# Kernel tuning notes

Measured on AMD Instinct MI355X. Metric: run time of the kernel, lower is better.

Reference implementation:

```python
import jax, jax.numpy as jnp
from jax import lax

D_MODEL = 1024
BATCH = 2
SEQ = 8192
DEPTH = 2

GRID_W = 64
CTX_LEN = 256
HEAD_DIM = 64
N_HEADS_A = 8
N_KV_A = 2
N_HEADS_B = 8
N_HEADS_C = 8
N_KV_C = 2
MIX_WIDTH = HEAD_DIM * (N_HEADS_A + N_HEADS_B + N_HEADS_C)
Q_BLOCK = 128
NB_ROWS = 8
NB_COLS = 16
WINDOW = 128
ROPE_THETA = 10000.0
EPS = 1e-6
IN_SIZES = (
    N_HEADS_A * HEAD_DIM, N_KV_A * HEAD_DIM, N_KV_A * HEAD_DIM,
    N_HEADS_B * HEAD_DIM, N_HEADS_B * HEAD_DIM, N_HEADS_B * HEAD_DIM,
    N_HEADS_C * HEAD_DIM, N_KV_C * HEAD_DIM, N_KV_C * HEAD_DIM,
    MIX_WIDTH,
)
IN_WIDTH = sum(IN_SIZES)


def rmsnorm(x, w):
    xf = x.astype(jnp.float32)
    y = xf * lax.rsqrt(jnp.mean(xf * xf, axis=-1, keepdims=True) + EPS)
    return y.astype(x.dtype) * w


def softmax_f32(s, dtype):
    return jax.nn.softmax(s.astype(jnp.float32), axis=-1).astype(dtype)


def heads(z, h):
    return z.reshape(z.shape[:-1] + (h, HEAD_DIM))


def split_cols(z):
    outs, off = [], 0
    for sz in IN_SIZES:
        outs.append(z[..., off:off + sz])
        off += sz
    return outs


def axial_rope(n, dtype):
    t = jnp.arange(n, dtype=jnp.int32)
    rows = (t // GRID_W).astype(jnp.float32)
    cols = (t % GRID_W).astype(jnp.float32)
    n_freq = HEAD_DIM // 4
    freq = ROPE_THETA ** (-jnp.arange(n_freq, dtype=jnp.float32) / n_freq)
    ang = jnp.concatenate([rows[:, None] * freq, cols[:, None] * freq], axis=-1)
    return jnp.cos(ang).astype(dtype), jnp.sin(ang).astype(dtype)


def apply_rope(x, cos, sin):
    x1, x2 = jnp.split(x, 2, axis=-1)
    c = cos[None, :, None, :]
    s = sin[None, :, None, :]
    return jnp.concatenate([x1 * c - x2 * s, x1 * s + x2 * c], axis=-1)


def global_gqa(q, k, v, qc, kc, vc, cos, sin, qn, kn, need_ctx):
    B, N = q.shape[0], q.shape[1]
    C = qc.shape[1]
    G = N_HEADS_A // N_KV_A
    scale = HEAD_DIM ** -0.5
    q = apply_rope(rmsnorm(heads(q, N_HEADS_A), qn), cos, sin) * scale
    k = apply_rope(rmsnorm(heads(k, N_KV_A), kn), cos, sin)
    v = heads(v, N_KV_A)
    qc = rmsnorm(heads(qc, N_HEADS_A), qn) * scale
    kc = rmsnorm(heads(kc, N_KV_A), kn)
    vc = heads(vc, N_KV_A)
    k_all = jnp.concatenate([k, kc], axis=1)
    v_all = jnp.concatenate([v, vc], axis=1)
    nblk = N // Q_BLOCK
    qb = q.reshape(B, nblk, Q_BLOCK, N_KV_A, G, HEAD_DIM).transpose(1, 0, 2, 3, 4, 5)

    def block(qi):
        s = jnp.einsum('bqhgd,bkhd->bhgqk', qi, k_all)
        p = softmax_f32(s, v_all.dtype)
        return jnp.einsum('bhgqk,bkhd->bqhgd', p, v_all)

    y = lax.map(block, qb).transpose(1, 0, 2, 3, 4, 5).reshape(B, N, N_HEADS_A * HEAD_DIM)
    yc = None
    if need_ctx:
        qcg = qc.reshape(B, C, N_KV_A, G, HEAD_DIM)
        p = softmax_f32(jnp.einsum('bqhgd,bkhd->bhgqk', qcg, kc), vc.dtype)
        yc = jnp.einsum('bhgqk,bkhd->bqhgd', p, vc).reshape(B, C, N_HEADS_A * HEAD_DIM)
    return y, yc


def neighbourhood_attn(q, k, v, qc, kc, vc, rpb, need_ctx):
    B, N = q.shape[0], q.shape[1]
    C = qc.shape[1]
    H = N_HEADS_B
    scale = HEAD_DIM ** -0.5
    rows = N // GRID_W
    kh = min(NB_ROWS, rows)
    kw = NB_COLS
    t = jnp.arange(N, dtype=jnp.int32)
    r = t // GRID_W
    col = t % GRID_W
    rs = jnp.clip(r - kh // 2, 0, rows - kh)
    cs = jnp.clip(col - kw // 2, 0, GRID_W - kw)
    key_r = rs[:, None, None] + jnp.arange(kh, dtype=jnp.int32)[None, :, None]
    key_c = cs[:, None, None] + jnp.arange(kw, dtype=jnp.int32)[None, None, :]
    idx = (key_r * GRID_W + key_c).reshape(N, kh * kw)
    rel = ((key_r - r[:, None, None] + NB_ROWS - 1) * (2 * NB_COLS - 1)
           + (key_c - col[:, None, None] + NB_COLS - 1)).reshape(N, kh * kw)
    rpb_flat = rpb.reshape(H, -1)
    q = heads(q, H) * scale
    k = heads(k, H)
    v = heads(v, H)
    qc = heads(qc, H) * scale
    kc = heads(kc, H)
    vc = heads(vc, H)
    nblk = N // Q_BLOCK
    kn = kh * kw
    xs = (q.reshape(B, nblk, Q_BLOCK, H, HEAD_DIM).transpose(1, 0, 2, 3, 4),
          idx.reshape(nblk, Q_BLOCK, kn), rel.reshape(nblk, Q_BLOCK, kn))

    def block(args):
        qi, ii, ri = args
        kg = jnp.take(k, ii, axis=1)
        vg = jnp.take(v, ii, axis=1)
        s_nb = jnp.einsum('bqhd,bqkhd->bhqk', qi, kg) + jnp.take(rpb_flat, ri, axis=1)[None]
        s_ctx = jnp.einsum('bqhd,bchd->bhqc', qi, kc)
        p = softmax_f32(jnp.concatenate([s_nb, s_ctx], axis=-1), v.dtype)
        return (jnp.einsum('bhqk,bqkhd->bqhd', p[..., :kn], vg)
                + jnp.einsum('bhqc,bchd->bqhd', p[..., kn:], vc))

    y = lax.map(block, xs).transpose(1, 0, 2, 3, 4).reshape(B, N, H * HEAD_DIM)
    yc = None
    if need_ctx:
        p = softmax_f32(jnp.einsum('bqhd,bchd->bhqc', qc, kc), vc.dtype)
        yc = jnp.einsum('bhqc,bchd->bqhd', p, vc).reshape(B, C, H * HEAD_DIM)
    return y, yc


def window_gqa(q, k, v, qc, kc, vc, cos, sin, sink, need_ctx):
    B, N = q.shape[0], q.shape[1]
    C = qc.shape[1]
    G = N_HEADS_C // N_KV_C
    scale = HEAD_DIM ** -0.5
    q = (apply_rope(heads(q, N_HEADS_C), cos, sin) * scale).reshape(B, N, N_KV_C, G, HEAD_DIM)
    k = apply_rope(heads(k, N_KV_C), cos, sin)
    v = heads(v, N_KV_C)
    qc = (heads(qc, N_HEADS_C) * scale).reshape(B, C, N_KV_C, G, HEAD_DIM)
    kc = heads(kc, N_KV_C)
    vc = heads(vc, N_KV_C)
    pad = ((0, 0), (WINDOW, WINDOW), (0, 0), (0, 0))
    kp = jnp.pad(k, pad)
    vp = jnp.pad(v, pad)
    span = Q_BLOCK + 2 * WINDOW
    sink_l = sink.astype(jnp.float32).reshape(N_KV_C, G)
    neg = jnp.finfo(jnp.float32).min
    nblk = N // Q_BLOCK
    qs = q.reshape(B, nblk, Q_BLOCK, N_KV_C, G, HEAD_DIM).transpose(1, 0, 2, 3, 4, 5)

    def block(args):
        i, qi = args
        start = i * Q_BLOCK
        kb = lax.dynamic_slice_in_dim(kp, start, span, axis=1)
        vb = lax.dynamic_slice_in_dim(vp, start, span, axis=1)
        qpos = start + jnp.arange(Q_BLOCK, dtype=jnp.int32)
        kpos = start - WINDOW + jnp.arange(span, dtype=jnp.int32)
        valid = (jnp.abs(qpos[:, None] - kpos[None, :]) <= WINDOW) & (kpos >= 0)[None, :] & (kpos < N)[None, :]
        s = jnp.where(valid, jnp.einsum('bqhgd,bkhd->bhgqk', qi, kb).astype(jnp.float32), neg)
        s_ctx = jnp.einsum('bqhgd,bkhd->bhgqk', qi, kc).astype(jnp.float32)
        s_sink = jnp.broadcast_to(sink_l[None, :, :, None, None], s.shape[:-1] + (1,))
        p = softmax_f32(jnp.concatenate([s, s_ctx, s_sink], axis=-1), v.dtype)
        return (jnp.einsum('bhgqk,bkhd->bqhgd', p[..., :span], vb)
                + jnp.einsum('bhgqk,bkhd->bqhgd', p[..., span:span + C], vc))

    y = lax.map(block, (jnp.arange(nblk, dtype=jnp.int32), qs))
    y = y.transpose(1, 0, 2, 3, 4, 5).reshape(B, N, N_HEADS_C * HEAD_DIM)
    yc = None
    if need_ctx:
        s = jnp.einsum('bqhgd,bkhd->bhgqk', qc, kc).astype(jnp.float32)
        s_sink = jnp.broadcast_to(sink_l[None, :, :, None, None], s.shape[:-1] + (1,))
        p = softmax_f32(jnp.concatenate([s, s_sink], axis=-1), vc.dtype)
        yc = jnp.einsum('bhgqk,bkhd->bqhgd', p[..., :C], vc).reshape(B, C, N_HEADS_C * HEAD_DIM)
    return y, yc


def layer(x, cx, c_silu, cctx_silu, norm_w, ada_w, ada_b, w_in, w_out, qn, kn, rpb, sink, cos, sin, need_ctx):
    mod = c_silu @ ada_w + ada_b
    mod_c = cctx_silu @ ada_w + ada_b
    shift, scale, gate = jnp.split(mod, 3, axis=-1)
    shift_c, scale_c, gate_c = jnp.split(mod_c, 3, axis=-1)
    hx = rmsnorm(x, norm_w) * (1 + scale[:, None, :]) + shift[:, None, :]
    hc = rmsnorm(cx, norm_w) * (1 + scale_c) + shift_c
    px = split_cols(hx @ w_in)
    pc = split_cols(hc @ w_in)
    ya, yca = global_gqa(px[0], px[1], px[2], pc[0], pc[1], pc[2], cos, sin, qn, kn, need_ctx)
    yb, ycb = neighbourhood_attn(px[3], px[4], px[5], pc[3], pc[4], pc[5], rpb, need_ctx)
    yc_, ycc = window_gqa(px[6], px[7], px[8], pc[6], pc[7], pc[8], cos, sin, sink, need_ctx)
    ux = jnp.concatenate([ya, yb, yc_], axis=-1) * jax.nn.silu(px[9])
    x = x + gate[:, None, :] * (ux @ w_out)
    if need_ctx:
        uc = jnp.concatenate([yca, ycb, ycc], axis=-1) * jax.nn.silu(pc[9])
        cx = cx + gate_c * (uc @ w_out)
    return x, cx


def setup_inputs(seed: int = 0) -> dict:
    key = jax.random.key(seed)
    ks = jax.random.split(key, 14)
    f32 = jnp.float32
    n_rel = (2 * NB_ROWS - 1, 2 * NB_COLS - 1)
    return {
        "x": jax.random.normal(ks[0], (BATCH, SEQ, D_MODEL), f32),
        "c": jax.random.normal(ks[1], (BATCH, D_MODEL), f32),
        "ctx": jax.random.normal(ks[2], (BATCH, CTX_LEN, D_MODEL), f32),
        "c_ctx": jax.random.normal(ks[3], (D_MODEL,), f32),
        "norm_w": 1.0 + 0.05 * jax.random.normal(ks[4], (DEPTH, D_MODEL), f32),
        "ada_w": jax.random.normal(ks[5], (DEPTH, D_MODEL, 3 * D_MODEL), f32) * D_MODEL ** -0.5,
        "ada_b": 0.02 * jax.random.normal(ks[6], (DEPTH, 3 * D_MODEL), f32),
        "w_in": jax.random.normal(ks[7], (DEPTH, D_MODEL, IN_WIDTH), f32) * D_MODEL ** -0.5,
        "w_out": jax.random.normal(ks[8], (DEPTH, MIX_WIDTH, D_MODEL), f32) * MIX_WIDTH ** -0.5,
        "q_norm_a": 1.0 + 0.05 * jax.random.normal(ks[9], (DEPTH, HEAD_DIM), f32),
        "k_norm_a": 1.0 + 0.05 * jax.random.normal(ks[10], (DEPTH, HEAD_DIM), f32),
        "rpb_b": 0.1 * jax.random.normal(ks[11], (DEPTH, N_HEADS_B) + n_rel, f32),
        "sink_c": 0.5 * jax.random.normal(ks[12], (DEPTH, N_HEADS_C), f32),
        "final_norm_w": 1.0 + 0.05 * jax.random.normal(ks[13], (D_MODEL,), f32),
    }


def reference(x, c, ctx, c_ctx, norm_w, ada_w, ada_b, w_in, w_out, q_norm_a, k_norm_a, rpb_b, sink_c, final_norm_w):
    n_tok = x.shape[1]
    cos, sin = axial_rope(n_tok, x.dtype)
    c_silu = jax.nn.silu(c)
    cctx_silu = jax.nn.silu(c_ctx)
    cx = ctx
    for l in range(DEPTH):
        x, cx = layer(x, cx, c_silu, cctx_silu, norm_w[l], ada_w[l], ada_b[l], w_in[l], w_out[l],
                      q_norm_a[l], k_norm_a[l], rpb_b[l], sink_c[l], cos, sin, l < DEPTH - 1)
    return rmsnorm(x, final_norm_w)
```

## Files before the change

### kernel.hip

```cpp
#include <hip/hip_runtime.h>
#include <cstdint>
#include <cstdio>

typedef unsigned short bf16_t;
typedef short bf16x8 __attribute__((ext_vector_type(8)));
typedef float f32x4 __attribute__((ext_vector_type(4)));
typedef unsigned u32x4 __attribute__((ext_vector_type(4)));
#define GAS __attribute__((address_space(1)))
#define LAS __attribute__((address_space(3)))

constexpr int DM = 1024, NB = 2, SEQ = 8192, CTX = 256;
constexpr int ML = NB * SEQ;
constexpr int MT = ML + NB * CTX;
constexpr int NIN = 4608, MIX = 1536;
constexpr int C_QA = 0, C_KA = 512, C_VA = 640, C_QB = 768, C_KB = 1280, C_VB = 1792, C_QC = 2304, C_KC = 2816, C_VC = 2944, C_G = 3072;
constexpr float LOG2E = 1.4426950408889634f;
constexpr float QSCALE = 0.125f * LOG2E;
constexpr float EPS = 1e-6f;
constexpr int NWAVES = 8, NTHREADS = 512;
#ifndef MK_PER_PHASE
#define MK_PER_PHASE 0
#endif
#ifndef PROBE_REP
#define PROBE_REP 0
#endif
constexpr int NPHASES = 10;

constexpr size_t MiB = 1u << 20;
constexpr size_t WS_CTL = 0, CTL_ZERO_BYTES = 1 * MiB;
constexpr size_t WS_MOD = 65536;
constexpr size_t WS_TAB = 1 * MiB;
constexpr size_t WS_WTIN = 4 * MiB;
constexpr size_t WS_WTOUT = 22 * MiB;
constexpr size_t WS_XCTX = 28 * MiB;
constexpr size_t WS_HXU = 32 * MiB;
constexpr size_t WS_P = 82 * MiB;
constexpr size_t WS_END = WS_P + (size_t)MT * NIN * 2;
static_assert(WS_END <= 256 * MiB, "ws map");
constexpr int CW_BAR = 4096;
constexpr int RING_BYTES = 131072, LDSCTL_OFF = RING_BYTES, MISC_OFF = LDSCTL_OFF + 320, LDS_BYTES = 147456;

__device__ __forceinline__ unsigned f2bf(float f) { unsigned u = __builtin_bit_cast(unsigned, f); return (u + 0x7fffu + ((u >> 16) & 1u)) >> 16; }
__device__ __forceinline__ float bf2f(unsigned h) { return __builtin_bit_cast(float, h << 16); }
__device__ __forceinline__ unsigned pk2(float lo, float hi) { return f2bf(lo) | (f2bf(hi) << 16); }
__device__ __forceinline__ float silu_f(float v) { return v / (1.f + __expf(-v)); }
__device__ __forceinline__ float wave_sum(float v) {
#pragma unroll
    for (int o = 1; o < 64; o <<= 1) v += __shfl_xor(v, o);
    return v;
}
#define LDS_WAIT() asm volatile("s_waitcnt lgkmcnt(0)" ::: "memory")
__device__ __forceinline__ int lane_id_fresh() { int l; asm volatile("v_mbcnt_lo_u32_b32 %0, -1, 0\n\tv_mbcnt_hi_u32_b32 %0, -1, %0" : "=v"(l)); return l; }

#define XB_TMO      128
#define XB_XCNT(j)  (256  + 64 * (j))
#define XB_XSUB(j)  (1280 + 64 * (j))
#define XB_XGEN(j)  (2304 + 64 * (j))
#define XB_TOP      3328
#define XB_TOPGEN   3392
#define XCD_BAR_WORDS 3456
#define XB_SPIN_CAP (1u << 18)
__device__ __forceinline__ unsigned xb_ld(unsigned* p)              { return __hip_atomic_load(p, __ATOMIC_RELAXED, __HIP_MEMORY_SCOPE_AGENT); }
__device__ __forceinline__ unsigned xb_add(unsigned* p, unsigned v) { return __hip_atomic_fetch_add(p, v, __ATOMIC_RELAXED, __HIP_MEMORY_SCOPE_AGENT); }
__device__ __forceinline__ unsigned xb_xcc_id() { return (unsigned)__builtin_amdgcn_s_getreg((3 << 11) | 20) & 0xFu; }
#define XB_SPIN(cond, bar) do { unsigned _sp = 0; while (cond) { __builtin_amdgcn_s_sleep(1); \
    if ((++_sp & 255u) == 0u) { if (xb_ld(&(bar)[XB_TMO])) break; if (_sp > XB_SPIN_CAP) { atomicAdd(&(bar)[XB_TMO], 1u); break; } } } } while (0)
struct XcdBarrier { unsigned* bar; unsigned x; volatile LAS unsigned* st; };
__device__ __forceinline__ XcdBarrier xcd_barrier_post(unsigned* bar, volatile LAS unsigned* st) {
    XcdBarrier b; b.bar = bar; b.x = xb_xcc_id(); b.st = st;
    if (threadIdx.x == 0) (void)xb_add(&bar[XB_XCNT(b.x)], 1u);
    return b;
}
// ... 77 lines not shown
        if (col0 < 512) kind = 1; else if (col0 < 640) kind = 2; else if (col0 < 768) kind = 0; else if (col0 < 1280) kind = 3; else if (col0 < 2304) kind = 0;
        else if (col0 < 2816) kind = 4; else if (col0 < 2944) kind = 5; else if (col0 < 3072) kind = 0; else kind = 6;
        kind = __builtin_amdgcn_readfirstlane(kind);
        const bool latent = u.pm < 64;
        const bool do_norm = kind == 1 || kind == 2, do_rope = (kind == 1 || kind == 2 || kind == 4 || kind == 5) && latent, do_scale = kind == 1 || kind == 3 || kind == 4;
        f32x4 wlo[2], whi[2];
        if (do_norm) { const float* w = kind == 1 ? qn : kn;
#pragma unroll
            for (int n = 0; n < 2; ++n) { wlo[n] = *(const f32x4*)(w + 8 * fq + 4 * n); whi[n] = *(const f32x4*)(w + 32 + 8 * fq + 4 * n); } }
#pragma unroll
        for (int ai = 0; ai < 2; ++ai)
#pragma unroll
            for (int m = 0; m < 4; ++m) {
                const int row = u.pm * BM + ai * HALF + wr * 64 + m * 16 + fr;
                f32x4 lo[2], hi[2];
#pragma unroll
                for (int n = 0; n < 2; ++n) { lo[n] = acc[ai][0][m][n]; hi[n] = acc[ai][1][m][n]; }
                if (do_norm) {
                    float ss = 0.f;
#pragma unroll
                    for (int n = 0; n < 2; ++n)
#pragma unroll
                        for (int j = 0; j < 4; ++j) ss += lo[n][j] * lo[n][j] + hi[n][j] * hi[n][j];
                    ss += __shfl_xor(ss, 16); ss += __shfl_xor(ss, 32);
                    const float rstd = rsqrtf(ss * (1.f / 64.f) + 1e-6f);
#pragma unroll
                    for (int n = 0; n < 2; ++n) { lo[n] = lo[n] * rstd * wlo[n]; hi[n] = hi[n] * rstd * whi[n]; }
                }
                if (do_rope) {
                    const int pr = (4 * u.pm + 2 * ai + wr) & 127, pc = 16 * m + fr;
                    const int pos = fq < 2 ? pr : pc;
                    const float* tp = tab + (pos * 16 + 8 * (fq & 1)) * 2;
#pragma unroll
                    for (int n = 0; n < 2; ++n) {
                        const f32x4 t0 = *(const f32x4*)(tp + 8 * n), t1 = *(const f32x4*)(tp + 8 * n + 4);
                        const float cs[4] = {t0[0], t0[2], t1[0], t1[2]}, sn[4] = {t0[1], t0[3], t1[1], t1[3]};
#pragma unroll
                        for (int j = 0; j < 4; ++j) { const float a = lo[n][j], b = hi[n][j]; lo[n][j] = a * cs[j] - b * sn[j]; hi[n][j] = a * sn[j] + b * cs[j]; }
                    }
                }
                if (do_scale) {
#pragma unroll
                    for (int n = 0; n < 2; ++n) { lo[n] = lo[n] * (0.125f * 1.4426950408889634f); hi[n] = hi[n] * (0.125f * 1.4426950408889634f); }
                }
                if (kind == 6) {
#pragma unroll
                    for (int n = 0; n < 2; ++n)
// ... 218 lines not shown
#pragma unroll
        for (int j = 0; j < 4; ++j) {
            const int k = 256 * j + 4 * lane;
            const f32x4 w = *(const f32x4*)(nw + k), sc = *(const f32x4*)(scale + k), sh = *(const f32x4*)(shift + k);
            float y[4];
#pragma unroll
            for (int e = 0; e < 4; ++e) y[e] = xv[j][e] * rstd * w[e] * (1.f + sc[e]) + sh[e];
            uint2 o; o.x = pk2(y[0], y[1]); o.y = pk2(y[2], y[3]);
            *(uint2*)(HX + (size_t)row * DM + k) = o;
        }
    }
}

namespace att {
typedef unsigned short bf16;
using bf16x8=__attribute__((ext_vector_type(8)))short;
using s16x4=__attribute__((ext_vector_type(4)))short;
using f32x16=__attribute__((ext_vector_type(16)))float;
using f32x4=__attribute__((ext_vector_type(4)))float;
using u32x4=__attribute__((ext_vector_type(4)))unsigned;
constexpr int PITCH=4608, UPITCH=1536, GCOL=3072;
constexpr int NW=8,QBLK=32,KVBLK=64;
constexpr int NSLOT=3, SLOTB=8192, OSTR=68  ;
constexpr int LDS_K=0, LDS_V=NSLOT*SLOTB, LDS_WS=2*NSLOT*SLOTB, LDS_OST=LDS_WS+NW*64*4, LDS_BIAS=LDS_OST+NW*32*OSTR*4, LDS_BYTES=LDS_BIAS+2048;
constexpr float L2E=1.4426950408889634f;
struct Unit {
  int type;
  int nt;
  int nlat;
  int ctx0, lat0;
  int first;
  int kcol, vcol;
  int qrow0, tq0;
  int h0, gqa;
};
__device__ __forceinline__ int crow(int r,int hi){return (r&3)+8*(r>>2)+4*hi;}
#define SBAR() __builtin_amdgcn_sched_barrier(0)
__device__ __forceinline__ void glds16(const void*gsrc,unsigned lds_dst){unsigned keep;
  asm volatile("s_mov_b32 %0, m0\n\ts_mov_b32 m0, %2\n\ts_nop 0\n\tglobal_load_lds_dwordx4 %1, off\n\ts_mov_b32 m0, %0":"=&s"(keep):"v"(gsrc),"s"(lds_dst):"memory");}
__device__ __forceinline__ float max3f(float a,float b,float c){float r;asm("v_max3_f32 %0, %1, %2, %3":"=v"(r):"v"(a),"v"(b),"v"(c));return r;}
__device__ __forceinline__ float max2f(float a,float b){float r;asm("v_max_f32_e32 %0, %1, %2":"=v"(r):"v"(a),"v"(b));return r;}
__device__ __forceinline__ float fadd_s(float a,float b){float r;asm("v_add_f32_e32 %0, %1, %2":"=v"(r):"v"(a),"v"(b));return r;}
__device__ __forceinline__ float fsub_s(float a,float b){float r;asm("v_sub_f32_e32 %0, %1, %2":"=v"(r):"v"(a),"v"(b));return r;}
typedef float f32x2_t __attribute__((ext_vector_type(2))); typedef __bf16 bf16x2_t __attribute__((ext_vector_type(2)));
__device__ __forceinline__ unsigned cvtpk_s(float lo,float hi){f32x2_t v={lo,hi};bf16x2_t b=__builtin_convertvector(v,bf16x2_t);return __builtin_bit_cast(unsigned,b);}
#define WAIT_BAR(N) asm volatile("s_waitcnt vmcnt(" #N ") lgkmcnt(0)\n\ts_barrier":::"memory")
__device__ __forceinline__ void qkt(f32x16&p0,f32x16&p1,const char*Kslot,const bf16x8*qr,const f32x16&negm,int r32,int hi){
  const char*kb=Kslot+hi*1024+r32*16;
  #pragma unroll
  for(int d0=0;d0<4;++d0){
    const bf16x8 b0=*reinterpret_cast<const bf16x8*>(kb+d0*2048);
    const bf16x8 b1=*reinterpret_cast<const bf16x8*>(kb+d0*2048+512);
    if(d0==0){p0=__builtin_amdgcn_mfma_f32_32x32x16_bf16(b0,qr[0],negm,0,0,0);p1=__builtin_amdgcn_mfma_f32_32x32x16_bf16(b1,qr[0],negm,0,0,0);}
    else{p0=__builtin_amdgcn_mfma_f32_32x32x16_bf16(b0,qr[d0],p0,0,0,0);p1=__builtin_amdgcn_mfma_f32_32x32x16_bf16(b1,qr[d0],p1,0,0,0);}}
}
typedef __attribute__((address_space(3))) const char* lds_cptr;
typedef short v4i16_t __attribute__((ext_vector_type(4)));
__device__ __forceinline__ void kload8(bf16x8*kf,lds_cptr kp){
  kf[0]=*(const __attribute__((address_space(3))) bf16x8*)(kp);      kf[1]=*(const __attribute__((address_space(3))) bf16x8*)(kp+512);
  kf[2]=*(const __attribute__((address_space(3))) bf16x8*)(kp+2048); kf[3]=*(const __attribute__((address_space(3))) bf16x8*)(kp+2560);
  kf[4]=*(const __attribute__((address_space(3))) bf16x8*)(kp+4096); kf[5]=*(const __attribute__((address_space(3))) bf16x8*)(kp+4608);
  kf[6]=*(const __attribute__((address_space(3))) bf16x8*)(kp+6144); kf[7]=*(const __attribute__((address_space(3))) bf16x8*)(kp+6656);
}
__device__ __forceinline__ void kload2(bf16x8*kf,lds_cptr kp,int j){ kf[2*j]=*(const __attribute__((address_space(3))) bf16x8*)(kp+j*2048); kf[2*j+1]=*(const __attribute__((address_space(3))) bf16x8*)(kp+j*2048+512); }
__device__ __forceinline__ s16x4 vtr(lds_cptr p){ return __builtin_bit_cast(s16x4,__builtin_amdgcn_ds_read_tr16_b64_v4i16((__attribute__((address_space(3))) v4i16_t*)p)); }
__device__ __forceinline__ float rowmax(const f32x16&p0,const f32x16&p1){
  float a=max3f(p0[0],p0[1],p1[0]),b=max3f(p0[2],p0[3],p1[1]);a=max3f(a,p1[2],p1[3]);
  #pragma unroll
  for(int r=4;r<16;r+=4){a=max3f(a,p0[r],p0[r+1]);b=max3f(b,p0[r+2],p0[r+3]);a=max3f(a,p1[r],p1[r+1]);b=max3f(b,p1[r+2],p1[r+3]);}
  const float m=max2f(a,b);
  auto rr=__builtin_amdgcn_permlane32_swap(__float_as_uint(m),__float_as_uint(m),false,false);
  return max2f(__uint_as_float(rr[0]),__uint_as_float(rr[1]));
}
__device__ __forceinline__ void pv(f32x16*o,int vb,bf16x8 pa0,bf16x8 pa1,bf16x8 pa2,bf16x8 pa3){
  #pragma unroll
  for(int d0=0;d0<2;++d0){s16x4 lo[4],hi[4];
    #pragma unroll
    for(int ks=0;ks<4;++ks){
      asm volatile("ds_read_b64_tr_b16 %0,%1 offset:%c2":"=&v"(lo[ks]):"v"(vb),"i"(d0*4096+ks*1024):"memory");
      asm volatile("ds_read_b64_tr_b16 %0,%1 offset:%c2":"=&v"(hi[ks]):"v"(vb),"i"(d0*4096+ks*1024+512):"memory");}
    asm volatile("s_waitcnt lgkmcnt(0)":::"memory");SBAR();
    #define PK(k) (bf16x8){lo[k][0],lo[k][1],lo[k][2],lo[k][3],hi[k][0],hi[k][1],hi[k][2],hi[k][3]}
    o[d0]=__builtin_amdgcn_mfma_f32_32x32x16_bf16(pa0,PK(0),o[d0],0,0,0);
    o[d0]=__builtin_amdgcn_mfma_f32_32x32x16_bf16(pa1,PK(1),o[d0],0,0,0);
    o[d0]=__builtin_amdgcn_mfma_f32_32x32x16_bf16(pa2,PK(2),o[d0],0,0,0);
    o[d0]=__builtin_amdgcn_mfma_f32_32x32x16_bf16(pa3,PK(3),o[d0],0,0,0);
    #undef PK
  }
}
template<int TYPE> __device__ __forceinline__ void amask(f32x16&c0,f32x16&c1,int li,int nlat,int mA,int mB,int u0,int u1,const float*bt){
  const float NEG=-INFINITY;
  bool dead = li>=nlat;
  if(TYPE==1) dead = dead || (unsigned)(li-u0)>=8u;
  if(dead){
    #pragma unroll
    for(int r=0;r<16;++r){c0[r]=NEG;c1[r]=NEG;}
    return; }
  if(TYPE==1){
    const float*row=bt+(li-u1+7)*31;
    #pragma unroll
    for(int r=0;r<16;++r){ const int kk0=(r&3)+8*(r>>2);
      int i0=kk0+mB; i0=i0<0?0:(i0>30?30:i0); int i1=kk0+32+mB; i1=i1<0?0:(i1>30?30:i1);
      const float b0=row[i0], b1=row[i1];
      c0[r]=((unsigned)(kk0+mA)<16u)?c0[r]+b0:NEG; c1[r]=((unsigned)(kk0+32+mA)<16u)?c1[r]+b1:NEG; }
  } else {
    const int base=mA+64*li;
    #pragma unroll
    for(int r=0;r<16;++r){ const int kk0=(r&3)+8*(r>>2);
      if((unsigned)(kk0+base)>256u)c0[r]=NEG; if((unsigned)(kk0+32+base)>256u)c1[r]=NEG; }
  }
}

template<int TYPE,int THRL,bool NOMAX> __device__ __forceinline__ void attn_unit(const Unit&ud,const bf16*__restrict__ P,bf16*__restrict__ U,const float*rpbl,const float*sinkl,char*shm,const int wid){
  int lane; asm volatile("v_mbcnt_lo_u32_b32 %0, -1, 0\n\tv_mbcnt_hi_u32_b32 %0, -1, %0":"=v"(lane));
  const int tid=wid*64+lane,r32=lane&31,hi=lane>>5;
  const int hq=ud.gqa?ud.h0+(wid&3):ud.h0, qoff=ud.gqa?32*(wid>>2):32*wid;
  const int qcol=(TYPE==0?0:TYPE==1?768:2304)+hq*64, ucol=TYPE*512+hq*64;
  const long qrow=ud.qrow0+qoff;
  const bf16*Qw=P+qrow*PITCH+qcol;
  const unsigned lds0=(unsigned)(uintptr_t)shm;
  float*wsf=(float*)(shm+LDS_WS)+wid*64;
  const bf16*ksrc=P+(long)lane*PITCH+ud.kcol+wid*8;
  const bf16*vsrc=P+(long)(16*(wid&3)+(lane>>2))*PITCH+ud.vcol+(wid>>2)*32+(lane&3)*8;
  const unsigned kdst=lds0+LDS_K+wid*1024, vdst=lds0+LDS_V+wid*1024;
  const int NT=ud.nt, nlat=ud.nlat;
  #define TROW(t) ((long)(((t)<4)?(ud.ctx0+64*(t)):(ud.lat0+64*((((t)-4)<nlat)?((t)-4):(nlat-1)))))
  #define DMA_K(t,slot) glds16(ksrc+TROW(t)*PITCH,(unsigned)__builtin_amdgcn_readfirstlane(kdst+(slot)))
  #define DMA_V(t,slot) glds16(vsrc+TROW(t)*PITCH,(unsigned)__builtin_amdgcn_readfirstlane(vdst+(slot)))
  const int vb0=(int)(lds0+LDS_V)+((lane>>4)&1)*32+(lane&3)*8+(4*hi+((lane&15)>>2))*64;
  const char*Kbase=shm+LDS_K; bf16x8 kf[8];
  const lds_cptr shm3=(lds_cptr)shm; const lds_cptr kp0=shm3+LDS_K+hi*1024+r32*16; const lds_cptr vp0=shm3+LDS_V+((lane>>4)&1)*32+(lane&3)*8+(4*hi+((lane&15)>>2))*64;
  int mA=0,mB=0,u0=0,u1=0; const float*bt=(const float*)(shm+LDS_BIAS);
  if(TYPE==1){ const int tqw=ud.tq0+qoff, qg=tqw>>6, qc=(tqw&63)+r32; int rs=qg-4; rs=rs<0?0:(rs>120?120:rs); int cs=qc-8; cs=cs<0?0:(cs>48?48:cs);
    mA=4*hi-cs; mB=4*hi-qc+15; u0=rs-ud.first; u1=qg-ud.first;
    float*btw=(float*)(shm+LDS_BIAS); for(int i=tid;i<465;i+=512)btw[i]=rpbl[hq*465+i]*L2E; }
  if(TYPE==2){ const int tq=ud.tq0+qoff+r32; mA=4*hi-(tq-64*ud.first)+128; }
  DMA_K(0,0);DMA_V(0,0);DMA_K(1,SLOTB);
  bf16x8 qr[4];
  #pragma unroll
  for(int d0=0;d0<4;++d0)qr[d0]=*reinterpret_cast<const bf16x8*>(&Qw[(long)r32*PITCH+d0*16+hi*8]);
  float mhat=0.f,l_reg=0.f;f32x16 o[2];o[0]=f32x16{};o[1]=f32x16{};f32x16 negm=f32x16{};if(!NOMAX)asm volatile("":"+v"(negm));
  #define NEGM (NOMAX?(f32x16){}:negm)
  #define AMASK(P0,P1,t) do{ if(TYPE!=0){ if((t)>=4) amask<TYPE>(P0,P1,(t)-4,nlat,mA,mB,u0,u1,bt); } }while(0)
  bool resc=false;
  #define START(P0,P1) do{ resc=false; if(!NOMAX){ const float rm=rowmax(P0,P1); \
    { const float dl=rm; mhat=fadd_s(mhat,dl); \
      _Pragma("unroll") for(int r=0;r<16;++r){P0[r]=fsub_s(P0[r],dl);P1[r]=fsub_s(P1[r],dl);} \
      _Pragma("unroll") for(int r=0;r<16;++r)negm[r]=-mhat; asm volatile("":"+v"(negm)); } } \
    _Pragma("unroll") for(int r=0;r<16;++r)P0[r]=__builtin_amdgcn_exp2f(P0[r]); }while(0)
  #define RESC() do{ if(!NOMAX&&resc){ asm volatile("s_waitcnt lgkmcnt(0)":::"memory"); \
      _Pragma("unroll") for(int d_=0;d_<2;++d_) _Pragma("unroll") for(int r=0;r<16;++r)o[d_][r]*=wsf[crow(r,hi)]; } }while(0)
  f32x16 pA0,pA1,pB0,pB1;
  int sl_prev=0,sl_cur=0,sl_next=SLOTB;
  #define ROT() do{sl_prev=sl_cur;sl_cur=sl_next;sl_next=(sl_next==(NSLOT-1)*SLOTB)?0:sl_next+SLOTB;}while(0)
  DMA_K(2,2*SLOTB);
  WAIT_BAR(3);
  qkt(pA0,pA1,Kbase,qr,NEGM,r32,hi);asm volatile("s_nop 15\n\ts_nop 7":"+v"(pA0),"+v"(pA1));
  START(pA0,pA1);
  _Pragma("unroll") for(int r=0;r<16;++r)pA1[r]=__builtin_amdgcn_exp2f(pA1[r]);
  WAIT_BAR(0);
  DMA_K(3,0);DMA_V(1,SLOTB);
  ROT();
  kload8(kf,kp0+sl_cur);
  WAIT_BAR(2);
  s16x4 vlo[8],vhi[8]; u32x4 pw0,pw1,pw2,pw3;
  #define PKW(P,B) cvtpk_s(P[B],P[B+1])
  #define PAF(k) __builtin_bit_cast(bf16x8,pw##k)
  #define VFR(i) (bf16x8){vlo[i][0],vlo[i][1],vlo[i][2],vlo[i][3],vhi[i][0],vhi[i][1],vhi[i][2],vhi[i][3]}
  #define PIN(x) asm volatile("":"+v"(x))
  #define MX3(a,b,c) __builtin_fmaxf(__builtin_fmaxf((a),(b)),(c))
  #define GAPA(MF,A0,A1,A2,A3,W0,W1,PW) do{ MF; sacc+=A0; sacc+=A1; sacc+=A2; sacc+=A3; PIN(sacc); W0; W1; PIN(PW); SBAR(); }while(0)
  #define EX(v) __builtin_amdgcn_exp2f(v)
  #define GAPB(MF,X,B) do{ MF; X[B]=EX(X[B]); X[B+1]=EX(X[B+1]); X[B+2]=EX(X[B+2]); X[B+3]=EX(X[B+3]); PIN(X); SBAR(); }while(0)
  #define VRD(i) do{ vlo[i]=vtr(vp_+(((i)>>2)*4096+((i)&3)*1024)); vhi[i]=vtr(vp_+(((i)>>2)*4096+((i)&3)*1024+512)); }while(0)
  #define KRD(G,j) do{ if(G){ kload2(kf,kp0+sl_next,j); SBAR(); } }while(0)
  #define STEP(C0,C1,P0,P1,t,GK,GV,GL) do{ SBAR(); \
    const lds_cptr vp_=vp0+sl_prev; \
    VRD(0); SBAR(); float sacc=(P0[0]+P0[1]); \
    GAPA(C0=__builtin_amdgcn_mfma_f32_32x32x16_bf16(kf[0],qr[0],NEGM,0,0,0), P0[2],P0[3],P0[4],P0[5],     pw0[0]=PKW(P0,0), pw0[1]=PKW(P0,2), pw0); \
    VRD(4); SBAR(); GAPA(C1=__builtin_amdgcn_mfma_f32_32x32x16_bf16(kf[1],qr[0],NEGM,0,0,0), P0[6],P0[7],P0[8],P0[9],     pw0[2]=PKW(P0,4), pw0[3]=PKW(P0,6), pw0); \
    VRD(1); SBAR(); GAPA(C0=__builtin_amdgcn_mfma_f32_32x32x16_bf16(kf[2],qr[1],C0,0,0,0),   P0[10],P0[11],P0[12],P0[13], pw1[0]=PKW(P0,8), pw1[1]=PKW(P0,10), pw1); \
    VRD(5); SBAR(); GAPA(C1=__builtin_amdgcn_mfma_f32_32x32x16_bf16(kf[3],qr[1],C1,0,0,0),   P0[14],P0[15],P1[0],P1[1],   pw1[2]=PKW(P0,12),pw1[3]=PKW(P0,14), pw1); \
    VRD(2); SBAR(); GAPA(C0=__builtin_amdgcn_mfma_f32_32x32x16_bf16(kf[4],qr[2],C0,0,0,0),   P1[2],P1[3],P1[4],P1[5],     pw2[0]=PKW(P1,0), pw2[1]=PKW(P1,2), pw2); \
    VRD(6); SBAR(); GAPA(C1=__builtin_amdgcn_mfma_f32_32x32x16_bf16(kf[5],qr[2],C1,0,0,0),   P1[6],P1[7],P1[8],P1[9],     pw2[2]=PKW(P1,4), pw2[3]=PKW(P1,6), pw2); \
    VRD(3); SBAR(); GAPA(C0=__builtin_amdgcn_mfma_f32_32x32x16_bf16(kf[6],qr[3],C0,0,0,0),   P1[10],P1[11],P1[12],P1[13], pw3[0]=PKW(P1,8), pw3[1]=PKW(P1,10), pw3); \
    VRD(7); SBAR(); GAPA(C1=__builtin_amdgcn_mfma_f32_32x32x16_bf16(kf[7],qr[3],C1,0,0,0),   P1[14],P1[15],0.f,0.f,       pw3[2]=PKW(P1,12),pw3[3]=PKW(P1,14), pw3); \
    l_reg+=sacc; \
    if(GK){DMA_K((t)+3,sl_cur);} if(GV){DMA_V((t)+1,sl_next);} \
    AMASK(C0,C1,t); \
    if(!NOMAX){ float a=MX3(C0[0],C0[1],C1[0]),b=MX3(C0[2],C0[3],C1[1]); a=MX3(a,C1[2],C1[3]); \
      _Pragma("unroll") for(int r=4;r<16;r+=4){a=MX3(a,C0[r],C0[r+1]);b=MX3(b,C0[r+2],C0[r+3]);a=MX3(a,C1[r],C1[r+1]);b=MX3(b,C1[r+2],C1[r+3]);} \
      float rm=__builtin_fmaxf(a,b); { auto rr=__builtin_amdgcn_permlane32_swap(__float_as_uint(rm),__float_as_uint(rm),false,false); rm=__builtin_fmaxf(__uint_as_float(rr[0]),__uint_as_float(rr[1])); } \
      resc=false; \
      if(__builtin_expect(__any(rm>(float)THRL),0)){ const float dl=__builtin_fmaxf(rm,0.f); mhat+=dl; \
        _Pragma("unroll") for(int r=0;r<16;++r){C0[r]-=dl;C1[r]-=dl;} \
        _Pragma("unroll") for(int r=0;r<16;++r)negm[r]=-mhat; asm volatile("":"+v"(negm)); \
        const float f=__builtin_amdgcn_exp2f(-dl); l_reg*=f; if(hi==0)wsf[r32]=f; resc=true; } } \
    SBAR(); \
    GAPB(o[0]=__builtin_amdgcn_mfma_f32_32x32x16_bf16(PAF(0),VFR(0),o[0],0,0,0), C0,0); \
    GAPB(o[1]=__builtin_amdgcn_mfma_f32_32x32x16_bf16(PAF(0),VFR(4),o[1],0,0,0), C0,4); \
    KRD(GL,0); GAPB(o[0]=__builtin_amdgcn_mfma_f32_32x32x16_bf16(PAF(1),VFR(1),o[0],0,0,0), C0,8); \
    KRD(GL,1); GAPB(o[1]=__builtin_amdgcn_mfma_f32_32x32x16_bf16(PAF(1),VFR(5),o[1],0,0,0), C0,12); \
    KRD(GL,2); GAPB(o[0]=__builtin_amdgcn_mfma_f32_32x32x16_bf16(PAF(2),VFR(2),o[0],0,0,0), C1,0); \
    KRD(GL,3); GAPB(o[1]=__builtin_amdgcn_mfma_f32_32x32x16_bf16(PAF(2),VFR(6),o[1],0,0,0), C1,4); \
    GAPB(o[0]=__builtin_amdgcn_mfma_f32_32x32x16_bf16(PAF(3),VFR(3),o[0],0,0,0), C1,8); \
    GAPB(o[1]=__builtin_amdgcn_mfma_f32_32x32x16_bf16(PAF(3),VFR(7),o[1],0,0,0), C1,12); \
    }while(0)
  int t=1;
  if(TYPE==0){
    for(;t+5<NT;t+=2){
      STEP(pB0,pB1,pA0,pA1,t,true,true,true);     WAIT_BAR(2); RESC(); ROT();
      STEP(pA0,pA1,pB0,pB1,t+1,true,true,true);   WAIT_BAR(2); RESC(); ROT();
    }
  }
  #define ENDW(tt) do{ if((tt)+3<NT){WAIT_BAR(2);} else if((tt)+2<NT){WAIT_BAR(1);} else {WAIT_BAR(0);} }while(0)
  for(;t+1<NT;t+=2){
    STEP(pB0,pB1,pA0,pA1,t,(t+3<NT),(t+1<NT),(t+1<NT));       ENDW(t);   RESC(); ROT();
    STEP(pA0,pA1,pB0,pB1,t+1,(t+4<NT),(t+2<NT),(t+2<NT));     ENDW(t+1); RESC(); ROT();
  }
  STEP(pB0,pB1,pA0,pA1,NT-1,false,false,false); RESC();
  { float sacc=pB0[0]+pB0[1]; _Pragma("unroll") for(int r=2;r<16;++r)sacc+=pB0[r]; _Pragma("unroll") for(int r=0;r<16;++r)sacc+=pB1[r]; l_reg+=sacc;
    pw0=(u32x4){PKW(pB0,0),PKW(pB0,2),PKW(pB0,4),PKW(pB0,6)};pw1=(u32x4){PKW(pB0,8),PKW(pB0,10),PKW(pB0,12),PKW(pB0,14)};pw2=(u32x4){PKW(pB1,0),PKW(pB1,2),PKW(pB1,4),PKW(pB1,6)};pw3=(u32x4){PKW(pB1,8),PKW(pB1,10),PKW(pB1,12),PKW(pB1,14)};
    SBAR(); pv(o,vb0+sl_cur,PAF(0),PAF(1),PAF(2),PAF(3)); }
  #undef PKW
  #undef PAF
  #undef VFR
  #undef PIN
  #undef MX3
  #undef GAPA
  #undef GAPB
  #undef EX
  #undef VRD
  #undef KRD
  #undef STEP
  #undef ENDW
  {auto rr=__builtin_amdgcn_permlane32_swap(__float_as_uint(l_reg),__float_as_uint(l_reg),false,false);l_reg=__uint_as_float(rr[0])+__uint_as_float(rr[1]);}
  if(TYPE==2) l_reg+=__builtin_amdgcn_exp2f(sinkl[hq]*L2E-mhat);
  if(hi==0)wsf[32+r32]=l_reg;asm volatile("s_waitcnt lgkmcnt(0)":::"memory");
  float rli[16];
  #pragma unroll
  for(int r=0;r<16;++r)rli[r]=__builtin_amdgcn_rcpf(wsf[32+crow(r,hi)]);
  { float*stg=(float*)(shm+LDS_OST)+wid*(32*OSTR);
    #pragma unroll
    for(int r=0;r<16;++r){const int orow=crow(r,hi);
      #pragma unroll
      for(int d0=0;d0<2;++d0)stg[orow*OSTR+d0*32+r32]=o[d0][r]*rli[r];}
    asm volatile("s_waitcnt lgkmcnt(0)":::"memory");
    #pragma unroll
    for(int i=0;i<4;++i){const int row=i*8+(lane>>3),ch=lane&7;
      const f32x4 a=*(const f32x4*)(stg+row*OSTR+ch*8), b=*(const f32x4*)(stg+row*OSTR+ch*8+4);
      const u32x4 g=*(const u32x4*)(P+(qrow+row)*PITCH+GCOL+ucol+ch*8);
      u32x4 w;
      w.x=cvtpk_s(a[0]*__uint_as_float(g.x<<16),a[1]*__uint_as_float(g.x&0xffff0000u)); w.y=cvtpk_s(a[2]*__uint_as_float(g.y<<16),a[3]*__uint_as_float(g.y&0xffff0000u));
      w.z=cvtpk_s(b[0]*__uint_as_float(g.z<<16),b[1]*__uint_as_float(g.z&0xffff0000u)); w.w=cvtpk_s(b[2]*__uint_as_float(g.w<<16),b[3]*__uint_as_float(g.w&0xffff0000u));
      *(u32x4*)(U+(qrow+row)*UPITCH+ucol+ch*8)=w; } }
  asm volatile("s_waitcnt lgkmcnt(0)\n\ts_barrier":::"memory");
  #undef TROW
  #undef DMA_K
  #undef DMA_V
// ... 4 lines not shown
  #undef ROT
}
constexpr int THRL_DEFAULT=8;
__device__ __forceinline__ Unit unit_A(int ua){ Unit u; const int b=ua>>8,h=(ua>>5)&7,qb=ua&31; u.type=0; u.nt=132; u.nlat=128; u.ctx0=16384+256*b; u.lat0=8192*b; u.first=0;
  u.kcol=512+64*(h>>2); u.vcol=640+64*(h>>2); u.qrow0=8192*b+256*qb; u.tq0=256*qb; u.h0=h; u.gqa=0; return u; }
__device__ __forceinline__ Unit unit_B(int ub){ Unit u; const int b=ub>>8,h=(ub>>5)&7,qb=ub&31; u.type=1;
  int f=4*qb-4; f=f<0?0:(f>120?120:f); int l=4*qb+3-4; l=l<0?0:(l>120?120:l); l+=7;
  u.first=f; u.nlat=l-f+1; u.nt=(4+u.nlat+1)&~1; u.ctx0=16384+256*b; u.lat0=8192*b+64*f;
  u.kcol=1280+64*h; u.vcol=1792+64*h; u.qrow0=8192*b+256*qb; u.tq0=256*qb; u.h0=h; u.gqa=0; return u; }
__device__ __forceinline__ Unit unit_C(int uc){ Unit u; const int b=uc>>8,kvh=(uc>>7)&1,qb=uc&127; u.type=2;
  const int f=qb-2<0?0:qb-2, l=qb+2>127?127:qb+2;
  u.first=f; u.nlat=l-f+1; u.nt=(4+u.nlat+1)&~1; u.ctx0=16384+256*b; u.lat0=8192*b+64*f;
  u.kcol=2816+64*kvh; u.vcol=2944+64*kvh; u.qrow0=8192*b+64*qb; u.tq0=64*qb; u.h0=4*kvh; u.gqa=1; return u; }
__device__ __forceinline__ Unit unit_ctx(int ux){ Unit u; const int type=ux>>4,b=(ux>>3)&1,h=ux&7; u.type=type; u.nt=4; u.nlat=0; u.ctx0=16384+256*b; u.lat0=0; u.first=0;
  const int kvh=(type==1)?h:(h>>2); u.kcol=(type==0?512:type==1?1280:2816)+64*kvh; u.vcol=(type==0?640:type==1?1792:2944)+64*kvh;
  u.qrow0=16384+256*b; u.tq0=0; u.h0=h; u.gqa=0; return u; }
__device__ __forceinline__ void run_unit(const Unit&u,const bf16*P,bf16*U,const float*rpbl,const float*sinkl,char*lds,const int wid,const bool nomaxA){
  if(u.type==0){ if(nomaxA) attn_unit<0,THRL_DEFAULT,true>(u,P,U,rpbl,sinkl,lds,wid); else attn_unit<0,THRL_DEFAULT,false>(u,P,U,rpbl,sinkl,lds,wid); }
  else if(u.type==1) attn_unit<1,THRL_DEFAULT,false>(u,P,U,rpbl,sinkl,lds,wid);
  else attn_unit<2,THRL_DEFAULT,false>(u,P,U,rpbl,sinkl,lds,wid);
}
__device__ __forceinline__ void attn_phase(int vcu,int G,const bf16*P,bf16*U,const float*rpbl,const float*sinkl,const float*qnl,const float*knl,bool need_ctx,char*lds,const int wid){
  bool nomaxA; { const int l=lane_id_fresh(); float a=fabsf(qnl[l]),b=fabsf(knl[l]);
    _Pragma("unroll") for(int o=1;o<64;o<<=1){ a=fmaxf(a,__shfl_xor(a,o)); b=fmaxf(b,__shfl_xor(b,o)); }
    nomaxA=__builtin_amdgcn_readfirstlane((int)(11.6f*a*b<80.f))!=0; }
  for(int rep=0;rep<((PROBE_REP&16)?2:1);++rep) for(int ua=2*vcu;ua<512;ua+=2*G){ run_unit(unit_A(ua),P,U,rpbl,sinkl,lds,wid,nomaxA); run_unit(unit_A(ua+1),P,U,rpbl,sinkl,lds,wid,nomaxA); }
  for(int rep=0;rep<((PROBE_REP&32)?2:1);++rep) for(int ub=2*vcu;ub<512;ub+=2*G){ run_unit(unit_B(ub),P,U,rpbl,sinkl,lds,wid,nomaxA); run_unit(unit_B(ub+1),P,U,rpbl,sinkl,lds,wid,nomaxA); }
  for(int rep=0;rep<((PROBE_REP&64)?2:1);++rep) for(int uc=2*vcu;uc<512;uc+=2*G){ run_unit(unit_C(uc),P,U,rpbl,sinkl,lds,wid,nomaxA); run_unit(unit_C(uc+1),P,U,rpbl,sinkl,lds,wid,nomaxA); }
  if(need_ctx) for(int ux=vcu;ux<48;ux+=G) run_unit(unit_ctx(ux),P,U,rpbl,sinkl,lds,wid,nomaxA);
}
#undef SBAR
#undef WAIT_BAR
}

__device__ __forceinline__ void phase_final_norm(const Ctx& F0, float* x, const float* w) {
    const Ctx F = fresh(F0);
    const int gw = F.vcu * NWAVES + F.wave, NGW = F.G * NWAVES, lane = F.lane;
    for (int row = gw; row < ML; row += NGW) {
        float* xr = x + (size_t)row * DM;
        f32x4 xv[4]; float ss = 0.f;
#pragma unroll
        for (int j = 0; j < 4; ++j) { xv[j] = *(const f32x4*)(xr + 256 * j + 4 * lane); ss += xv[j][0] * xv[j][0] + xv[j][1] * xv[j][1] + xv[j][2] * xv[j][2] + xv[j][3] * xv[j][3]; }
        const float rstd = rsqrtf(wave_sum(ss) * (1.f / DM) + EPS);
#pragma unroll
        for (int j = 0; j < 4; ++j) { const f32x4 wv = *(const f32x4*)(w + 256 * j + 4 * lane); f32x4 y = xv[j] * rstd * wv; *(f32x4*)(xr + 256 * j + 4 * lane) = y; }
    }
}

// ... 124 lines not shown
```

Measured before the change: 1.338 ms.

## Table-driven neighbourhood bias/mask, skip interior sliding-window masks, swizzle reductions

The neighbourhood-attention mask and bias are now read from padded LDS tables: a zero-padded 15x128 relative-bias table plus a 0/-inf column-validity table. This replaces per-element clamped index arithmetic and compares with two LDS loads and adds. Sliding-window blocks that lie fully inside the band now skip masking entirely. Wave reductions use ds_swizzle plus permlane32_swap instead of shfl_xor chains, and the negm update is confined to type-A attention. The AMASK macro also subtracts the running max after masking, which adds per-element work, and the larger bias table costs more LDS and setup.

```diff
diff --git a/kernel.hip b/kernel.hip
--- a/kernel.hip
+++ b/kernel.hip
@@ -44,10 +44,17 @@
 __device__ __forceinline__ float bf2f(unsigned h) { return __builtin_bit_cast(float, h << 16); }
 __device__ __forceinline__ unsigned pk2(float lo, float hi) { return f2bf(lo) | (f2bf(hi) << 16); }
 __device__ __forceinline__ float silu_f(float v) { return v / (1.f + __expf(-v)); }
+template <int M> __device__ __forceinline__ float swz_xor(float v) { return __builtin_bit_cast(float, __builtin_amdgcn_ds_swizzle(__builtin_bit_cast(int, v), (M << 10) | 0x1f)); }
+__device__ __forceinline__ void swap32(float v, float& lo, float& hi) { float a = v, b = v; asm volatile("s_nop 1\n\tv_permlane32_swap_b32 %0, %1" : "+v"(a), "+v"(b)); lo = a; hi = b; }
+__device__ __forceinline__ float half_sum(float v) { float a, b; swap32(v, a, b); return a + b; }
+__device__ __forceinline__ float half_max(float v) { float a, b; swap32(v, a, b); return fmaxf(a, b); }
 __device__ __forceinline__ float wave_sum(float v) {
-#pragma unroll
-    for (int o = 1; o < 64; o <<= 1) v += __shfl_xor(v, o);
-    return v;
+    v += swz_xor<1>(v); v += swz_xor<2>(v); v += swz_xor<4>(v); v += swz_xor<8>(v); v += swz_xor<16>(v);
+    return half_sum(v);
+}
+__device__ __forceinline__ float wave_max(float v) {
+    v = fmaxf(v, swz_xor<1>(v)); v = fmaxf(v, swz_xor<2>(v)); v = fmaxf(v, swz_xor<4>(v)); v = fmaxf(v, swz_xor<8>(v)); v = fmaxf(v, swz_xor<16>(v));
+    return half_max(v);
 }
 #define LDS_WAIT() asm volatile("s_waitcnt lgkmcnt(0)" ::: "memory")
 __device__ __forceinline__ int lane_id_fresh() { int l; asm volatile("v_mbcnt_lo_u32_b32 %0, -1, 0\n\tv_mbcnt_hi_u32_b32 %0, -1, %0" : "=v"(l)); return l; }
@@ -171,7 +178,7 @@
                     for (int n = 0; n < 2; ++n)
 #pragma unroll
                         for (int j = 0; j < 4; ++j) ss += lo[n][j] * lo[n][j] + hi[n][j] * hi[n][j];
-                    ss += __shfl_xor(ss, 16); ss += __shfl_xor(ss, 32);
+                    ss += swz_xor<16>(ss); ss = half_sum(ss);
                     const float rstd = rsqrtf(ss * (1.f / 64.f) + 1e-6f);
 #pragma unroll
                     for (int n = 0; n < 2; ++n) { lo[n] = lo[n] * rstd * wlo[n]; hi[n] = hi[n] * rstd * whi[n]; }
@@ -436,7 +443,9 @@
 constexpr int PITCH=4608, UPITCH=1536, GCOL=3072;
 constexpr int NW=8,QBLK=32,KVBLK=64;
 constexpr int NSLOT=3, SLOTB=8192, OSTR=68  ;
-constexpr int LDS_K=0, LDS_V=NSLOT*SLOTB, LDS_WS=2*NSLOT*SLOTB, LDS_OST=LDS_WS+NW*64*4, LDS_BIAS=LDS_OST+NW*32*OSTR*4, LDS_BYTES=LDS_BIAS+2048;
+constexpr int LDS_K=0, LDS_V=NSLOT*SLOTB, LDS_WS=2*NSLOT*SLOTB, LDS_OST=LDS_WS+NW*64*4, LDS_BYTES=LDS_OST+NW*32*OSTR*4;
+constexpr int LDS_BETA=LDS_BYTES  , LDS_T=LDS_BETA+15*128*4  , LDS_TABLES_END=LDS_T+512;
+static_assert(LDS_TABLES_END<=131072,"attention LDS map");
 constexpr float L2E=1.4426950408889634f;
 struct Unit {
   int type;
@@ -483,8 +492,7 @@
   #pragma unroll
   for(int r=4;r<16;r+=4){a=max3f(a,p0[r],p0[r+1]);b=max3f(b,p0[r+2],p0[r+3]);a=max3f(a,p1[r],p1[r+1]);b=max3f(b,p1[r+2],p1[r+3]);}
   const float m=max2f(a,b);
-  auto rr=__builtin_amdgcn_permlane32_swap(__float_as_uint(m),__float_as_uint(m),false,false);
-  return max2f(__uint_as_float(rr[0]),__uint_as_float(rr[1]));
+  float ma,mb; swap32(m,ma,mb); return max2f(ma,mb);
 }
 __device__ __forceinline__ void pv(f32x16*o,int vb,bf16x8 pa0,bf16x8 pa1,bf16x8 pa2,bf16x8 pa3){
   #pragma unroll
@@ -502,21 +510,20 @@
     #undef PK
   }
 }
-template<int TYPE> __device__ __forceinline__ void amask(f32x16&c0,f32x16&c1,int li,int nlat,int mA,int mB,int u0,int u1,const float*bt){
+template<int TYPE> __device__ __forceinline__ void amask(f32x16&c0,f32x16&c1,int li,int nlat,int mA,int mB,int u0,int u1,const char*shm){
   const float NEG=-INFINITY;
   bool dead = li>=nlat;
   if(TYPE==1) dead = dead || (unsigned)(li-u0)>=8u;
+  if(TYPE==2&&!dead){ const int d=64*li-u0; if(d>=-97&&d<=65) return; }
   if(dead){
     #pragma unroll
     for(int r=0;r<16;++r){c0[r]=NEG;c1[r]=NEG;}
     return; }
   if(TYPE==1){
-    const float*row=bt+(li-u1+7)*31;
+    const float*brow=(const float*)(shm+LDS_BETA)+(li-u1+7)*128+mB;
+    const float*trow=(const float*)(shm+LDS_T)+mA;
     #pragma unroll
-    for(int r=0;r<16;++r){ const int kk0=(r&3)+8*(r>>2);
-      int i0=kk0+mB; i0=i0<0?0:(i0>30?30:i0); int i1=kk0+32+mB; i1=i1<0?0:(i1>30?30:i1);
-      const float b0=row[i0], b1=row[i1];
-      c0[r]=((unsigned)(kk0+mA)<16u)?c0[r]+b0:NEG; c1[r]=((unsigned)(kk0+32+mA)<16u)?c1[r]+b1:NEG; }
+    for(int r=0;r<16;++r){ const int kk0=(r&3)+8*(r>>2); c0[r]+=brow[kk0]+trow[kk0]; c1[r]+=brow[kk0+32]+trow[kk0+32]; }
   } else {
     const int base=mA+64*li;
     #pragma unroll
@@ -544,23 +551,26 @@
   const int vb0=(int)(lds0+LDS_V)+((lane>>4)&1)*32+(lane&3)*8+(4*hi+((lane&15)>>2))*64;
   const char*Kbase=shm+LDS_K; bf16x8 kf[8];
   const lds_cptr shm3=(lds_cptr)shm; const lds_cptr kp0=shm3+LDS_K+hi*1024+r32*16; const lds_cptr vp0=shm3+LDS_V+((lane>>4)&1)*32+(lane&3)*8+(4*hi+((lane&15)>>2))*64;
-  int mA=0,mB=0,u0=0,u1=0; const float*bt=(const float*)(shm+LDS_BIAS);
-  if(TYPE==1){ const int tqw=ud.tq0+qoff, qg=tqw>>6, qc=(tqw&63)+r32; int rs=qg-4; rs=rs<0?0:(rs>120?120:rs); int cs=qc-8; cs=cs<0?0:(cs>48?48:cs);
-    mA=4*hi-cs; mB=4*hi-qc+15; u0=rs-ud.first; u1=qg-ud.first;
-    float*btw=(float*)(shm+LDS_BIAS); for(int i=tid;i<465;i+=512)btw[i]=rpbl[hq*465+i]*L2E; }
-  if(TYPE==2){ const int tq=ud.tq0+qoff+r32; mA=4*hi-(tq-64*ud.first)+128; }
+  int mA=0,mB=0,u0=0,u1=0;
+  if(TYPE==1){ const int tqw=ud.tq0+qoff, qg=tqw>>6, qc=(tqw&63)+r32; int rs=qg-4; rs=rs<0?0:(rs>120?120:rs);
+    int cs=qc-8; cs=cs<0?0:(cs>48?48:cs); mA=48-cs+4*hi; mB=63-qc+4*hi; u0=rs-ud.first; u1=qg-ud.first;
+    float*btw=(float*)(shm+LDS_BETA); for(int i=tid;i<15*128;i+=512){ const int d=i>>7, ti=(i&127)-48; btw[i]=(ti>=0&&ti<=30)?rpbl[hq*465+d*31+ti]*L2E:0.f; } }
+  if(TYPE==2){ const int tq=ud.tq0+qoff+r32; mA=4*hi-(tq-64*ud.first)+128; u0=ud.tq0+qoff-64*ud.first; }
   DMA_K(0,0);DMA_V(0,0);DMA_K(1,SLOTB);
   bf16x8 qr[4];
   #pragma unroll
   for(int d0=0;d0<4;++d0)qr[d0]=*reinterpret_cast<const bf16x8*>(&Qw[(long)r32*PITCH+d0*16+hi*8]);
-  float mhat=0.f,l_reg=0.f;f32x16 o[2];o[0]=f32x16{};o[1]=f32x16{};f32x16 negm=f32x16{};if(!NOMAX)asm volatile("":"+v"(negm));
-  #define NEGM (NOMAX?(f32x16){}:negm)
-  #define AMASK(P0,P1,t) do{ if(TYPE!=0){ if((t)>=4) amask<TYPE>(P0,P1,(t)-4,nlat,mA,mB,u0,u1,bt); } }while(0)
+  constexpr bool UNEG=(TYPE==0)&&!NOMAX;
+  float mhat=0.f,l_reg=0.f;f32x16 o[2],negm; { float z=0.f; asm volatile("":"+v"(z));
+    _Pragma("unroll") for(int r=0;r<16;++r){o[0][r]=z;o[1][r]=z;negm[r]=z;} }
+  if(UNEG)asm volatile("":"+v"(negm));
+  #define NEGM (UNEG?negm:(f32x16){})
+  #define AMASK(P0,P1,t) do{ if(TYPE!=0){ if((t)>=4) amask<TYPE>(P0,P1,(t)-4,nlat,mA,mB,u0,u1,shm); _Pragma("unroll") for(int r=0;r<16;++r){P0[r]-=mhat;P1[r]-=mhat;} } }while(0)
   bool resc=false;
   #define START(P0,P1) do{ resc=false; if(!NOMAX){ const float rm=rowmax(P0,P1); \
     { const float dl=rm; mhat=fadd_s(mhat,dl); \
       _Pragma("unroll") for(int r=0;r<16;++r){P0[r]=fsub_s(P0[r],dl);P1[r]=fsub_s(P1[r],dl);} \
-      _Pragma("unroll") for(int r=0;r<16;++r)negm[r]=-mhat; asm volatile("":"+v"(negm)); } } \
+      if(UNEG){ _Pragma("unroll") for(int r=0;r<16;++r)negm[r]=-mhat; asm volatile("":"+v"(negm)); } } } \
     _Pragma("unroll") for(int r=0;r<16;++r)P0[r]=__builtin_amdgcn_exp2f(P0[r]); }while(0)
   #define RESC() do{ if(!NOMAX&&resc){ asm volatile("s_waitcnt lgkmcnt(0)":::"memory"); \
       _Pragma("unroll") for(int d_=0;d_<2;++d_) _Pragma("unroll") for(int r=0;r<16;++r)o[d_][r]*=wsf[crow(r,hi)]; } }while(0)
@@ -604,11 +614,11 @@
     AMASK(C0,C1,t); \
     if(!NOMAX){ float a=MX3(C0[0],C0[1],C1[0]),b=MX3(C0[2],C0[3],C1[1]); a=MX3(a,C1[2],C1[3]); \
       _Pragma("unroll") for(int r=4;r<16;r+=4){a=MX3(a,C0[r],C0[r+1]);b=MX3(b,C0[r+2],C0[r+3]);a=MX3(a,C1[r],C1[r+1]);b=MX3(b,C1[r+2],C1[r+3]);} \
-      float rm=__builtin_fmaxf(a,b); { auto rr=__builtin_amdgcn_permlane32_swap(__float_as_uint(rm),__float_as_uint(rm),false,false); rm=__builtin_fmaxf(__uint_as_float(rr[0]),__uint_as_float(rr[1])); } \
+      float rm=__builtin_fmaxf(a,b); { float ma_,mb_; swap32(rm,ma_,mb_); rm=__builtin_fmaxf(ma_,mb_); } \
       resc=false; \
       if(__builtin_expect(__any(rm>(float)THRL),0)){ const float dl=__builtin_fmaxf(rm,0.f); mhat+=dl; \
         _Pragma("unroll") for(int r=0;r<16;++r){C0[r]-=dl;C1[r]-=dl;} \
-        _Pragma("unroll") for(int r=0;r<16;++r)negm[r]=-mhat; asm volatile("":"+v"(negm)); \
+        if(UNEG){ _Pragma("unroll") for(int r=0;r<16;++r)negm[r]=-mhat; asm volatile("":"+v"(negm)); } \
         const float f=__builtin_amdgcn_exp2f(-dl); l_reg*=f; if(hi==0)wsf[r32]=f; resc=true; } } \
     SBAR(); \
     GAPB(o[0]=__builtin_amdgcn_mfma_f32_32x32x16_bf16(PAF(0),VFR(0),o[0],0,0,0), C0,0); \
@@ -648,7 +658,7 @@
   #undef KRD
   #undef STEP
   #undef ENDW
-  {auto rr=__builtin_amdgcn_permlane32_swap(__float_as_uint(l_reg),__float_as_uint(l_reg),false,false);l_reg=__uint_as_float(rr[0])+__uint_as_float(rr[1]);}
+  { float la,lb; swap32(l_reg,la,lb); l_reg=la+lb; }
   if(TYPE==2) l_reg+=__builtin_amdgcn_exp2f(sinkl[hq]*L2E-mhat);
   if(hi==0)wsf[32+r32]=l_reg;asm volatile("s_waitcnt lgkmcnt(0)":::"memory");
   float rli[16];
@@ -699,8 +709,10 @@
 }
 __device__ __forceinline__ void attn_phase(int vcu,int G,const bf16*P,bf16*U,const float*rpbl,const float*sinkl,const float*qnl,const float*knl,bool need_ctx,char*lds,const int wid){
   bool nomaxA; { const int l=lane_id_fresh(); float a=fabsf(qnl[l]),b=fabsf(knl[l]);
-    _Pragma("unroll") for(int o=1;o<64;o<<=1){ a=fmaxf(a,__shfl_xor(a,o)); b=fmaxf(b,__shfl_xor(b,o)); }
-    nomaxA=__builtin_amdgcn_readfirstlane((int)(11.6f*a*b<80.f))!=0; }
+    a=wave_max(a); b=wave_max(b);
+    nomaxA=__builtin_amdgcn_readfirstlane((int)(11.6f*a*b<80.f))!=0;
+    float*tt=(float*)(lds+LDS_T); { const int i=wid*64+l; if(i<128){ const int x=i-48; tt[i]=(x>=0&&x<16)?0.f:-INFINITY; } }
+    __syncthreads(); }
   for(int rep=0;rep<((PROBE_REP&16)?2:1);++rep) for(int ua=2*vcu;ua<512;ua+=2*G){ run_unit(unit_A(ua),P,U,rpbl,sinkl,lds,wid,nomaxA); run_unit(unit_A(ua+1),P,U,rpbl,sinkl,lds,wid,nomaxA); }
   for(int rep=0;rep<((PROBE_REP&32)?2:1);++rep) for(int ub=2*vcu;ub<512;ub+=2*G){ run_unit(unit_B(ub),P,U,rpbl,sinkl,lds,wid,nomaxA); run_unit(unit_B(ub+1),P,U,rpbl,sinkl,lds,wid,nomaxA); }
   for(int rep=0;rep<((PROBE_REP&64)?2:1);++rep) for(int uc=2*vcu;uc<512;uc+=2*G){ run_unit(unit_C(uc),P,U,rpbl,sinkl,lds,wid,nomaxA); run_unit(unit_C(uc+1),P,U,rpbl,sinkl,lds,wid,nomaxA); }
```

Measured after the change: 1.320 ms. About the same (-1.3%).
